# Kernel optimization log

Hardware: AMD Instinct MI355X
Metric: run time of the kernel (lower is better)

Reference implementation:

```python
"""One inference step of a 4-layer hybrid causal decoder trunk, run for a prompt group and a sample group that share every parameter array.

Layer l (sandwich RMSNorm around every sub-layer; post-norm output added to the residual):
  x += 0.5 * post(SwiGLU_a(pre(x)))                          (macaron half-step FFN #1)
  even l: x += post(W_out[ B*conv3(C*h) | pool_mix(u) ])     (A short gated conv || B multi-scale pooling)
          with [h | C | B | u] = W_in pre(x)  (one combined input projection)
  odd  l: x += post(W_o SWA_GQA_sinks(pre(x)))               (C: sliding-window GQA, T5 relative bias, sinks)
  x += 0.5 * post(SwiGLU_b(pre(x)))                          (macaron half-step FFN #2)

Inputs:
  x_prompt   (BATCH, SEQ, D_MODEL)          positions 0..SEQ-1
  x_sample   (DEC_BATCH, DEC_SEQ, D_MODEL)  positions PAST_LEN..PAST_LEN+DEC_SEQ-1
  state_conv (N_EVEN, DEC_BATCH, CONV_K-1, D_CONV)       last 2 conv-input rows (C*h) per even layer
  state_pool (N_EVEN, DEC_BATCH, POOL_CTX, D_POOL)       last 15 pooling-input rows (u) per even layer
  cache_k    (N_ODD, DEC_BATCH, KV_BUF, N_KV_HEADS, HEAD_DIM)  last KV_BUF keys per odd layer
  cache_v    (N_ODD, DEC_BATCH, KV_BUF, N_KV_HEADS, HEAD_DIM)  last KV_BUF values per odd layer
  followed by the weights.

Returns (y_prompt, y_sample,
         conv_prompt (N_EVEN, BATCH, 2, D_CONV), pool_prompt (N_EVEN, BATCH, 15, D_POOL),
         k_prompt (N_ODD, BATCH, KV_BUF, N_KV_HEADS, HEAD_DIM), v_prompt (same),
         conv_sample (N_EVEN, DEC_BATCH, 2, D_CONV), pool_sample (N_EVEN, DEC_BATCH, 15, D_POOL),
         k_sample (N_ODD, DEC_BATCH, KV_BUF, N_KV_HEADS, HEAD_DIM), v_sample (same))
with y_prompt (BATCH, SEQ, D_MODEL) and y_sample (DEC_BATCH, DEC_SEQ, D_MODEL).
"""
import math
import jax, jax.numpy as jnp
from jax import lax

D_MODEL = 2048
BATCH = 4
SEQ = 2048
DEPTH = 4
DEC_BATCH = 32
DEC_SEQ = 8
PAST_LEN = 16384

N_EVEN = (DEPTH + 1) // 2
N_ODD = DEPTH // 2
D_FF = ((8 * D_MODEL // 3 + 127) // 128) * 128
D_CONV = D_MODEL // 2
CONV_K = 3
D_POOL = D_MODEL // 2
POOL_WINDOWS = (2, 4, 8, 16)
N_POOL_GROUPS = len(POOL_WINDOWS)
POOL_GW = D_POOL // N_POOL_GROUPS
POOL_CTX = max(POOL_WINDOWS) - 1
HEAD_DIM = 64
N_HEADS = D_MODEL // HEAD_DIM
N_KV_HEADS = N_HEADS // 8
GQ = N_HEADS // N_KV_HEADS
WINDOW = 128
BLOCK = WINDOW
KV_BUF = min(WINDOW, PAST_LEN)
ATTN_SCALE = HEAD_DIM ** -0.5
N_BUCKETS = 32
MAX_DISTANCE = 128
EPS = 1e-6
NEG = -1e30


def rms_norm(x, g):
    xf = x.astype(jnp.float32)
    y = xf * lax.rsqrt(jnp.mean(xf * xf, axis=-1, keepdims=True) + EPS)
    return (y * g.astype(jnp.float32)).astype(x.dtype)


def swiglu(x, w_in, w_out):
    gate, up = jnp.split(x @ w_in, 2, axis=-1)
    return (jax.nn.silu(gate) * up) @ w_out


def short_conv(v, ctx, w):
    L = v.shape[1]
    ext = jnp.concatenate([ctx.astype(v.dtype), v], axis=1)
    y = w[0] * ext[:, 0:L]
    for k in range(1, CONV_K):
        y = y + w[k] * ext[:, k:k + L]
    return y, ext[:, -(CONV_K - 1):]


def pool_mix(u, ctx, p0, w_grp, scale):
    N, L, _ = u.shape
    ext = jnp.concatenate([ctx.astype(u.dtype), u], axis=1)
    extf = ext.astype(jnp.float32)
    cs = jnp.concatenate([jnp.zeros((N, 1, D_POOL), jnp.float32), jnp.cumsum(extf, axis=1)], axis=1)
    end = cs[:, POOL_CTX + 1:POOL_CTX + 1 + L]
    pos = p0 + jnp.arange(L)
    uf = u.astype(jnp.float32)
    outs = []
    for gi, w in enumerate(POOL_WINDOWS):
        c0, c1 = gi * POOL_GW, (gi + 1) * POOL_GW
        start = cs[:, POOL_CTX + 1 - w:POOL_CTX + 1 - w + L, c0:c1]
        cnt = jnp.minimum(w, pos + 1).astype(jnp.float32)[None, :, None]
        outs.append((end[..., c0:c1] - start) / cnt - uf[..., c0:c1])
    d = jnp.stack(outs, axis=2).astype(u.dtype)
    y = jnp.einsum('nlgc,gcd->nlgd', d, w_grp).reshape(N, L, D_POOL)
    return y * scale, ext[:, -POOL_CTX:]


def t5_bucket(dist):
    max_exact = N_BUCKETS // 2
    n = jnp.maximum(dist, 0)
    ratio = jnp.log(jnp.maximum(n, 1).astype(jnp.float32) / max_exact) / math.log(MAX_DISTANCE / max_exact)
    large = jnp.minimum(max_exact + (ratio * (N_BUCKETS - max_exact)).astype(jnp.int32), N_BUCKETS - 1)
    return jnp.where(n < max_exact, n, large)


def sink_attend(q, k, v, dist, valid, sinks, rel_bias):
    Qn, Sn = dist.shape
    s = jnp.einsum('nbqkgd,nbskd->nbkgqs', q, k, preferred_element_type=jnp.float32) * ATTN_SCALE
    bias = rel_bias[t5_bucket(dist)].astype(jnp.float32)
    s = s + bias.transpose(2, 0, 1).reshape(N_KV_HEADS, GQ, Qn, Sn)
    s = jnp.where(valid[None, :, None, None], s, NEG)
    sink = sinks.astype(jnp.float32).reshape(N_KV_HEADS, GQ)[:, :, None, None]
    m = jnp.maximum(jnp.max(s, axis=-1, keepdims=True), sink)
    p = jnp.exp(s - m)
    p = p / (jnp.sum(p, axis=-1, keepdims=True) + jnp.exp(sink - m))
    return jnp.einsum('nbkgqs,nbskd->nbqkgd', p.astype(v.dtype), v)


def attn_prompt(q, k, v, sinks, rel_bias):
    N, L = q.shape[:2]
    nb = L // BLOCK
    qb = q.reshape(N, nb, BLOCK, N_KV_HEADS, GQ, HEAD_DIM)

    def band(t):
        tb = t.reshape(N, nb, BLOCK, N_KV_HEADS, HEAD_DIM)
        prev = jnp.concatenate([jnp.zeros_like(tb[:, :1]), tb[:, :-1]], axis=1)
        return jnp.concatenate([prev, tb], axis=2)

    qi = jnp.arange(BLOCK)[:, None]
    sj = jnp.arange(2 * BLOCK)[None, :]
    dist = BLOCK + qi - sj
    blk = jnp.arange(nb)[:, None, None]
    valid = (dist >= 0) & (dist <= WINDOW) & ((blk - 1) * BLOCK + sj >= 0)
    o = sink_attend(qb, band(k), band(v), dist, valid, sinks, rel_bias)
    return o.reshape(N, L, N_HEADS * HEAD_DIM)


def attn_sample(q, k, v, k_ctx, v_ctx, sinks, rel_bias):
    N, L = q.shape[:2]
    W = k_ctx.shape[1]
    kk = jnp.concatenate([k_ctx.astype(k.dtype), k], axis=1)
    vv = jnp.concatenate([v_ctx.astype(v.dtype), v], axis=1)
    qi = jnp.arange(L)[:, None]
    sj = jnp.arange(W + L)[None, :]
    dist = qi + W - sj
    valid = ((dist >= 0) & (dist <= WINDOW))[None]
    o = sink_attend(q.reshape(N, 1, L, N_KV_HEADS, GQ, HEAD_DIM), kk[:, None], vv[:, None],
                    dist, valid, sinks, rel_bias)
    return o.reshape(N, L, N_HEADS * HEAD_DIM), kk[:, -W:], vv[:, -W:]


def _trunk(x, conv_ctx, pool_ctx, k_ctx, v_ctx, p0, prompt, norm_g, w_ffn_in, w_ffn_out,
           w_mix_in, conv_w, pool_w, pool_scale, w_mix_out, w_qkv, w_o, attn_sinks, rel_bias):
    new_conv, new_pool, new_k, new_v = [], [], [], []
    for i in range(DEPTH):
        g = norm_g[i]
        x = x + 0.5 * rms_norm(swiglu(rms_norm(x, g[0]), w_ffn_in[i, 0], w_ffn_out[i, 0]), g[1])
        h = rms_norm(x, g[2])
        j = i // 2
        if i % 2 == 0:
            z = h @ w_mix_in[j]
            hc, gc, gb, u = jnp.split(z, [D_CONV, 2 * D_CONV, 3 * D_CONV], axis=-1)
            yc, cc = short_conv(gc * hc, conv_ctx[j], conv_w[j])
            yp, pc = pool_mix(u, pool_ctx[j], p0, pool_w[j], pool_scale[j])
            mix = jnp.concatenate([gb * yc, yp], axis=-1) @ w_mix_out[j]
            new_conv.append(cc)
            new_pool.append(pc)
        else:
            n, l = h.shape[:2]
            q, k, v = jnp.split(h @ w_qkv[j], [N_HEADS * HEAD_DIM, (N_HEADS + N_KV_HEADS) * HEAD_DIM], axis=-1)
            k = k.reshape(n, l, N_KV_HEADS, HEAD_DIM)
            v = v.reshape(n, l, N_KV_HEADS, HEAD_DIM)
            if prompt:
                att = attn_prompt(q, k, v, attn_sinks[j], rel_bias)
                kc, vc = k[:, -KV_BUF:], v[:, -KV_BUF:]
            else:
                att, kc, vc = attn_sample(q, k, v, k_ctx[j], v_ctx[j], attn_sinks[j], rel_bias)
            mix = att @ w_o[j]
            new_k.append(kc)
            new_v.append(vc)
        x = x + rms_norm(mix, g[3])
        x = x + 0.5 * rms_norm(swiglu(rms_norm(x, g[4]), w_ffn_in[i, 1], w_ffn_out[i, 1]), g[5])
    return x, jnp.stack(new_conv), jnp.stack(new_pool), jnp.stack(new_k), jnp.stack(new_v)


def setup_inputs(seed: int = 0) -> dict:
    key = jax.random.key(seed)
    ks = jax.random.split(key, 18)

    def nrm(k, shape, scale):
        return jax.random.normal(k, shape, jnp.float32) * scale

    return {
        "x_prompt": nrm(ks[0], (BATCH, SEQ, D_MODEL), 1.0),
        "x_sample": nrm(ks[1], (DEC_BATCH, DEC_SEQ, D_MODEL), 1.0),
        "state_conv": nrm(ks[2], (N_EVEN, DEC_BATCH, CONV_K - 1, D_CONV), 1.0),
        "state_pool": nrm(ks[3], (N_EVEN, DEC_BATCH, POOL_CTX, D_POOL), 1.0),
        "cache_k": nrm(ks[4], (N_ODD, DEC_BATCH, KV_BUF, N_KV_HEADS, HEAD_DIM), 1.0),
        "cache_v": nrm(ks[5], (N_ODD, DEC_BATCH, KV_BUF, N_KV_HEADS, HEAD_DIM), 1.0),
        "norm_g": 1.0 + nrm(ks[6], (DEPTH, 6, D_MODEL), 0.05),
        "w_ffn_in": nrm(ks[7], (DEPTH, 2, D_MODEL, 2 * D_FF), D_MODEL ** -0.5),
        "w_ffn_out": nrm(ks[8], (DEPTH, 2, D_FF, D_MODEL), D_FF ** -0.5),
        "w_mix_in": nrm(ks[9], (N_EVEN, D_MODEL, 3 * D_CONV + D_POOL), D_MODEL ** -0.5),
        "conv_w": nrm(ks[10], (N_EVEN, CONV_K, D_CONV), CONV_K ** -0.5),
        "pool_w": nrm(ks[11], (N_EVEN, N_POOL_GROUPS, POOL_GW, POOL_GW), POOL_GW ** -0.5),
        "pool_scale": 1.0 + nrm(ks[12], (N_EVEN, D_POOL), 0.1),
        "w_mix_out": nrm(ks[13], (N_EVEN, D_CONV + D_POOL, D_MODEL), (D_CONV + D_POOL) ** -0.5),
        "w_qkv": nrm(ks[14], (N_ODD, D_MODEL, (N_HEADS + 2 * N_KV_HEADS) * HEAD_DIM), D_MODEL ** -0.5),
        "w_o": nrm(ks[15], (N_ODD, N_HEADS * HEAD_DIM, D_MODEL), (N_HEADS * HEAD_DIM) ** -0.5),
        "attn_sinks": nrm(ks[16], (N_ODD, N_HEADS), 0.5),
        "rel_bias": nrm(ks[17], (N_BUCKETS, N_HEADS), 0.5),
    }


def reference(x_prompt, x_sample, state_conv, state_pool, cache_k, cache_v, norm_g, w_ffn_in,
              w_ffn_out, w_mix_in, conv_w, pool_w, pool_scale, w_mix_out, w_qkv, w_o,
              attn_sinks, rel_bias):
    nbp = x_prompt.shape[0]
    conv0 = jnp.zeros((N_EVEN, nbp, CONV_K - 1, D_CONV), x_prompt.dtype)
    pool0 = jnp.zeros((N_EVEN, nbp, POOL_CTX, D_POOL), x_prompt.dtype)
    y_prompt, conv_p, pool_p, k_p, v_p = _trunk(
        x_prompt, conv0, pool0, None, None, 0, True, norm_g, w_ffn_in, w_ffn_out,
        w_mix_in, conv_w, pool_w, pool_scale, w_mix_out, w_qkv, w_o, attn_sinks, rel_bias)
    y_sample, conv_s, pool_s, k_s, v_s = _trunk(
        x_sample, state_conv, state_pool, cache_k, cache_v, PAST_LEN, False, norm_g, w_ffn_in,
        w_ffn_out, w_mix_in, conv_w, pool_w, pool_scale, w_mix_out, w_qkv, w_o, attn_sinks, rel_bias)
    return (y_prompt, y_sample, conv_p, pool_p, k_p, v_p, conv_s, pool_s, k_s, v_s)
```

## Files before the change

kernel.hip:

```cpp
#include <hip/hip_runtime.h>
#include <cstdio>
#include <cstdint>

#define LAS __attribute__((address_space(3)))
#define GAS __attribute__((address_space(1)))

namespace pg8 {
typedef unsigned short bf16_t;
typedef short bf16x8 __attribute__((ext_vector_type(8)));
typedef float f32x4 __attribute__((ext_vector_type(4)));
typedef float f32x2 __attribute__((ext_vector_type(2)));
typedef unsigned u32x4 __attribute__((ext_vector_type(4)));
constexpr int BM = 256, BK = 64, HALF = 128, HTB = HALF * BK * 2, STAGE_BYTES = 8 * HTB, NXCD = 8, WGM = 8;

__host__ __device__ __forceinline__ int lds_byte(int r, int c) { const int st = (r >> 4) * 2 + (c >> 5), rr = r & 15, cc = c & 31, ob = rr * 64 + cc * 2; return st * 1024 + (ob ^ (((ob >> 9) & 1) << 5)); }
__host__ __device__ __forceinline__ void stage_rc(int b, int& R, int& C) { const int st = b / 1024, sb = b % 1024, swz = sb ^ (((sb >> 9) & 1) << 5); R = (st >> 1) * 16 + swz / 64; C = (st & 1) * 32 + (swz % 64) / 2; }
__host__ __device__ __forceinline__ int perm32(int rho) { const int n = rho >> 4, i = rho & 15; return 8 * (i >> 2) + 4 * n + (i & 3); }

struct Unit { int pm, pn; };
struct Gemm { const bf16_t* A; const bf16_t* Bt; int K, lda, ldb; size_t a_pm, a_pn, b_pn, b_pm; };
__device__ __forceinline__ Gemm plain_gemm(const bf16_t* A, const bf16_t* Bt, int K, int lda, int ldb) { return Gemm{A, Bt, K, lda, ldb, (size_t)BM * lda * 2, 0, (size_t)BM * ldb * 2, 0}; }

struct StaticOrder {
    int nM, nN, nwg, G, c;
// ... 15 lines not shown
    float* C; int ldc;
    __device__ __forceinline__ void operator()(const f32x4 (&acc)[2][2][4][2], const Unit& u, int wr, int wc, int fr, int fq) const {
        const int row0 = u.pm * BM + wr * 64 + fr, col0 = u.pn * BM + wc * 32 + 4 * fq;
#pragma unroll
        for (int ai = 0; ai < 2; ++ai)
#pragma unroll
            for (int m = 0; m < 4; ++m) { float* rowp = C + (size_t)(row0 + ai * HALF + m * 16) * ldc + col0;
#pragma unroll
                for (int bj = 0; bj < 2; ++bj)
#pragma unroll
                    for (int n = 0; n < 2; ++n) *(f32x4*)(rowp + bj * HALF + n * 16) = acc[ai][bj][m][n]; }
    }
};
struct EpiBf16S {
    static constexpr bool PERM = true, AFTER_DRAIN = false;
    bf16_t* O; int ldc; const float* scale; int col_off;
    __device__ __forceinline__ void operator()(const f32x4 (&acc)[2][2][4][2], const Unit& u, int wr, int wc, int fr, int fq) const {
        const int row0 = u.pm * BM + wr * 64 + fr; const int col0 = u.pn * BM + wc * 32 + 8 * fq;
        f32x4 sv[2][2];
#pragma unroll
        for (int bj = 0; bj < 2; ++bj)
#pragma unroll
            for (int n = 0; n < 2; ++n) sv[bj][n] = scale ? *(const f32x4*)(scale + col0 + bj * HALF + 4 * n) : (f32x4){1.f, 1.f, 1.f, 1.f};
#pragma unroll
        for (int ai = 0; ai < 2; ++ai)
#pragma unroll
            for (int m = 0; m < 4; ++m) { bf16_t* rowp = O + (size_t)(row0 + ai * HALF + m * 16) * ldc + col_off + col0;
#pragma unroll
                for (int bj = 0; bj < 2; ++bj) { const f32x4 v0 = acc[ai][bj][m][0] * sv[bj][0], v1 = acc[ai][bj][m][1] * sv[bj][1];
                    u32x4 w; w.x = cvt_pk_bf16(v0[0], v0[1]); w.y = cvt_pk_bf16(v0[2], v0[3]); w.z = cvt_pk_bf16(v1[0], v1[1]); w.w = cvt_pk_bf16(v1[2], v1[3]);
                    *(u32x4*)(rowp + bj * HALF) = w; } }
    }
};
__device__ __forceinline__ f32x2 silu_mul2(f32x2 g, f32x2 u) {
    const f32x2 t = g * u, a = g * -1.44269504089f;
    f32x2 e; e.x = __builtin_amdgcn_exp2f(a.x); e.y = __builtin_amdgcn_exp2f(a.y);
    const f32x2 d = e + 1.0f;
    f32x2 r; r.x = __builtin_amdgcn_rcpf(d.x); r.y = __builtin_amdgcn_rcpf(d.y);
    return t * r;
}
struct EpiSwiGLU {
    static constexpr bool PERM = true, AFTER_DRAIN = false;
    bf16_t* O; int ldc;
    __device__ __forceinline__ void operator()(const f32x4 (&acc)[2][2][4][2], const Unit& u, int wr, int wc, int fr, int fq) const {
        const int row0 = u.pm * BM + wr * 64 + fr; const int col0 = u.pn * HALF + wc * 32 + 8 * fq;
#pragma unroll
        for (int ai = 0; ai < 2; ++ai)
#pragma unroll
            for (int m = 0; m < 4; ++m) { bf16_t* rowp = O + (size_t)(row0 + ai * HALF + m * 16) * ldc + col0;
                const f32x4 g0 = acc[ai][0][m][0], g1 = acc[ai][0][m][1], u0 = acc[ai][1][m][0], u1 = acc[ai][1][m][1];
                const f32x2 a = silu_mul2((f32x2){g0[0], g0[1]}, (f32x2){u0[0], u0[1]}), b = silu_mul2((f32x2){g0[2], g0[3]}, (f32x2){u0[2], u0[3]});
                const f32x2 c = silu_mul2((f32x2){g1[0], g1[1]}, (f32x2){u1[0], u1[1]}), d = silu_mul2((f32x2){g1[2], g1[3]}, (f32x2){u1[2], u1[3]});
                u32x4 w; w.x = cvt_pk_bf16(a.x, a.y); w.y = cvt_pk_bf16(b.x, b.y); w.z = cvt_pk_bf16(c.x, c.y); w.w = cvt_pk_bf16(d.x, d.y);
                *(u32x4*)rowp = w; }
    }
};

template <class Epi, class Sched, bool ALIGN_EPI = false, bool SP2 = false>
__device__ __forceinline__ void gemm_phase(LAS unsigned char* lds, const Gemm g, const Sched& S, const Epi& E) {
    int tid = threadIdx.x; asm volatile("" : "+v"(tid));
    const int wid = __builtin_amdgcn_readfirstlane(tid >> 6), lane = tid & 63, wr = wid >> 2, wc = wid & 3, fr = lane & 15, fq = lane >> 4;
    const int K = g.K, nt = K / BK;
    unsigned voffA[2], voffB[2];
#pragma unroll
    for (int i = 0; i < 2; ++i) { int R, C; stage_rc(tid * 16 + i * 8192, R, C); const int Rb = Epi::PERM ? ((R & ~31) + perm32(R & 31)) : R;
// ... 121 lines not shown
constexpr int CONV_PER_IDLE_WAVE = 6;
constexpr int D = 2048, MP = 8192, MS = 256, M = MP + MS, DFF = 5504, NFF = 2 * DFF, NMIX = 4096, NQKV = 2560, DCV = 1024;
constexpr int DFFP = 5632;
constexpr int KSL_FFN = 512, KSL_MIX = 256;
constexpr int NSL_FFN = DFFP / KSL_FFN, NSL_MIX = D / KSL_MIX;
constexpr int SEQ = 2048, NB = 4, DB = 32, DS = 8, NHEAD = 32, NKVH = 4, HD = 64, KVB = 128, PCTX = 15;
constexpr float EPS = 1e-6f;
constexpr float LOG2E = 1.4426950408889634f;

constexpr size_t O_Y = 0, O_CONVP = (size_t)M * D, O_POOLP = O_CONVP + 2 * NB * 2 * DCV, O_KP = O_POOLP + 2 * NB * PCTX * DCV, O_VP = O_KP + 2 * NB * KVB * 256,
                 O_CONVS = O_VP + 2 * NB * KVB * 256, O_POOLS = O_CONVS + 2 * DB * 2 * DCV, O_KS = O_POOLS + 2 * DB * PCTX * DCV, O_VS = O_KS + 2 * DB * KVB * 256, O_END = O_VS + 2 * DB * KVB * 256;
static_assert(O_END == 23273472, "output size");

constexpr size_t MiB = 1u << 20;
constexpr size_t WS_CTL = 0, CTL_ZERO_BYTES = 1 * MiB;
constexpr size_t WS_HB = 2 * MiB;
constexpr size_t WS_ACT = 36 * MiB;
constexpr size_t WS_Y = 128 * MiB;
constexpr size_t WS_Z = 194 * MiB;
constexpr size_t WS_CAT = 260 * MiB;
constexpr size_t WS_DP = 294 * MiB;
constexpr size_t WS_YP = 312 * MiB;
constexpr size_t WS_W = 360 * MiB;
constexpr size_t SZ_FFNIN = (size_t)NFF * D, SZ_FFNOUT = (size_t)D * DFFP, SZ_MIXIN = (size_t)NMIX * D, SZ_MIXOUT = (size_t)D * D, SZ_QKV = (size_t)NQKV * D, SZ_WO = (size_t)D * D, SZ_POOLW = 4 * 256 * 256;
constexpr size_t WO_FFNIN = 0, WO_FFNOUT = WO_FFNIN + 8 * SZ_FFNIN, WO_MIXIN = WO_FFNOUT + 8 * SZ_FFNOUT, WO_MIXOUT = WO_MIXIN + 2 * SZ_MIXIN, WO_QKV = WO_MIXOUT + 2 * SZ_MIXOUT,
                 WO_WO = WO_QKV + 2 * SZ_QKV, WO_POOLW = WO_WO + 2 * SZ_WO, WO_END = WO_POOLW + 2 * SZ_POOLW;
constexpr size_t WS_END = WS_W + WO_END * 2;
static_assert(WS_HB + (size_t)M * D * 2 <= WS_ACT && WS_ACT + (size_t)M * DFFP * 2 <= WS_Y && WS_Y + (size_t)M * D * 4 <= WS_Z && WS_Z + (size_t)M * NMIX * 2 <= WS_CAT && WS_CAT + (size_t)M * D * 2 <= WS_DP && WS_DP + (size_t)M * DCV * 2 <= WS_YP && WS_YP + (size_t)NSL_FFN * 256 * D * 4 <= WS_W, "ws map");
constexpr int CW_BAR = 4096;

// ... 65 lines not shown
        } else {
            XB_SPIN(xb_ld(&bar[XB_XGEN(bx)]) == gen, bar);
            __builtin_amdgcn_fence(__ATOMIC_ACQUIRE, "agent");
            asm volatile("s_waitcnt vmcnt(0)" ::: "memory");
        }
    }
    __syncthreads();
}

__device__ __forceinline__ float wave_sum(float v) {
#pragma unroll
    for (int o = 1; o < 64; o <<= 1) v += __shfl_xor(v, o);
    return v;
}

__device__ __forceinline__ void tr_item(const float* __restrict__ src, int sld, bf16* __restrict__ dst, int K  , int k0, LAS float* scr, int lane) {
    const GAS float* s = (const GAS float*)src + (size_t)(k0 + (lane >> 4)) * sld + (lane & 15) * 4;
    f32x4 v[16];
#pragma unroll
    for (int it = 0; it < 16; ++it) v[it] = *(const GAS f32x4*)(s + (size_t)(4 * it) * sld);
#pragma unroll
    for (int it = 0; it < 16; ++it) { LAS float* w = scr + ((lane >> 4) + 4 * it) * 65 + (lane & 15) * 4; w[0] = v[it].x; w[1] = v[it].y; w[2] = v[it].z; w[3] = v[it].w; }
    LDS_WAIT(); asm volatile("" ::: "memory");
    const int c = lane >> 3, n1 = lane & 7;
#pragma unroll
    for (int jj = 0; jj < 8; ++jj) { const int n = n1 + 8 * jj; const LAS float* r = scr + (8 * c) * 65 + n;
        v4u o; o.x = pk2(r[0], r[65]); o.y = pk2(r[2 * 65], r[3 * 65]); o.z = pk2(r[4 * 65], r[5 * 65]); o.w = pk2(r[6 * 65], r[7 * 65]);
        *(GAS v4u*)(dst + (size_t)n * K + k0 + 8 * c) = o; }
    LDS_WAIT(); asm volatile("" ::: "memory");
}

struct Args { const float* in[18]; float* out; unsigned char* ws; };
typedef const __attribute__((address_space(4))) Args CArgs;
__device__ __forceinline__ CArgs* fresh_args() { CArgs* p = (CArgs*)__builtin_amdgcn_kernarg_segment_ptr(); asm volatile("" : "+s"(p)); return p; }

// ... 8 lines not shown
}
__device__ __forceinline__ void conv_item(CArgs* ap, int it, LAS float* scr, int lane) {
    bf16* W = (bf16*)(ap->ws + WS_W);
    int l = 2 * (it / CI_PAIR), r = it % CI_PAIR; if (r >= CI_EVEN) { r -= CI_EVEN; l += 1; }
    const int odd = l & 1, j = l >> 1;
    int hl = 2 * l, kind;
    if (r < CI_FFNIN) kind = 0;
    else if ((r -= CI_FFNIN) < CI_FFNOUT) kind = 1;
    else if ((r -= CI_FFNOUT) < (odd ? CI_QKV : CI_MIXIN)) kind = odd ? 3 : 2;
    else if ((r -= (odd ? CI_QKV : CI_MIXIN)) < (odd ? 0 : CI_POOLW)) kind = 4;
    else if ((r -= (odd ? 0 : CI_POOLW)) < CI_SQ) kind = odd ? 6 : 5;
    else if ((r -= CI_SQ) < CI_FFNIN) { kind = 0; hl += 1; }
    else { r -= CI_FFNIN; kind = 1; hl += 1; }
    if (kind == 0) { constexpr int nbn = NFF / 64; const int kb = r / nbn, nb = r % nbn;
        const int n0 = nb * 64, tile = n0 >> 8, w = n0 & 255, scol = (w < 128) ? tile * 128 + w : DFF + tile * 128 + (w - 128);
        tr_item(ap->in[7] + (size_t)hl * D * NFF + scol, NFF, W + WO_FFNIN + (size_t)hl * SZ_FFNIN + (size_t)n0 * D, D, kb * 64, scr, lane); }
    else if (kind == 1) { constexpr int nbn = D / 64; const int kb = r / nbn, nb = r % nbn;
        tr_item(ap->in[8] + (size_t)hl * DFF * D + nb * 64, D, W + WO_FFNOUT + (size_t)hl * SZ_FFNOUT + (size_t)(nb * 64) * DFFP, DFFP, kb * 64, scr, lane); }
    else if (kind == 2) { constexpr int nbn = NMIX / 64; const int kb = r / nbn, nb = r % nbn;
        tr_item(ap->in[9] + (size_t)j * D * NMIX + nb * 64, NMIX, W + WO_MIXIN + (size_t)j * SZ_MIXIN + (size_t)(nb * 64) * D, D, kb * 64, scr, lane); }
    else if (kind == 3) { constexpr int nbn = NQKV / 64; const int kb = r / nbn, nb = r % nbn;
        tr_item(ap->in[14] + (size_t)j * D * NQKV + nb * 64, NQKV, W + WO_QKV + (size_t)j * SZ_QKV + (size_t)(nb * 64) * D, D, kb * 64, scr, lane); }
    else if (kind == 4) { const int mat = j * 4 + (r >> 4), rr = r & 15, kb = rr >> 2, nb = rr & 3;
        tr_item(ap->in[11] + (size_t)mat * 65536 + nb * 64, 256, W + WO_POOLW + (size_t)mat * 65536 + (size_t)(nb * 64) * 256, 256, kb * 64, scr, lane); }
    else { constexpr int nbn = D / 64; const int kb = r / nbn, nb = r % nbn;
        if (kind == 5) tr_item(ap->in[13] + (size_t)j * D * D + nb * 64, D, W + WO_MIXOUT + (size_t)j * SZ_MIXOUT + (size_t)(nb * 64) * D, D, kb * 64, scr, lane);
        else tr_item(ap->in[15] + (size_t)j * D * D + nb * 64, D, W + WO_WO + (size_t)j * SZ_WO + (size_t)(nb * 64) * D, D, kb * 64, scr, lane); }
}
__device__ __forceinline__ void conv_range(CArgs* ap, LAS unsigned char* lds, int lo, int hi, int w, int nworkers, int wave, int lane) {
    LAS float* scr = (LAS float*)(lds + wave * 16640);
    for (int it = lo + w; it < hi; it += nworkers) conv_item(ap, it, scr, lane);
}

__device__ __forceinline__ void prologue(CArgs* ap, LAS unsigned char* lds, int gw, int NGW, int wave, int lane) {
    struct { const float* in[18]; float* out; unsigned char* ws; } a;
    a.in[0] = ap->in[0]; a.in[1] = ap->in[1]; a.in[6] = ap->in[6]; a.out = ap->out; a.ws = ap->ws;
    bf16* W = (bf16*)(a.ws + WS_W);
    for (int r = gw * 4 + (lane >> 4); r < 8 * D + M; r += NGW * 4) {
        bf16* p = r < 8 * D ? W + WO_FFNOUT + (size_t)r * DFFP + DFF : (bf16*)(a.ws + WS_ACT) + (size_t)(r - 8 * D) * DFFP + DFF;
        *(GAS v4u*)(p + (lane & 15) * 8) = (v4u){0u, 0u, 0u, 0u}; }
    const GAS f32x4* g4 = (const GAS f32x4*)a.in[6];
    for (int row = gw; row < M; row += NGW) {
        const float* xr = row < MP ? a.in[0] + (size_t)row * D : a.in[1] + (size_t)(row - MP) * D;
        const GAS f32x4* x4 = (const GAS f32x4*)xr + lane;
        f32x4 v[8]; float ss = 0.f;
#pragma unroll
        for (int j = 0; j < 8; ++j) { v[j] = x4[64 * j]; ss += (v[j].x * v[j].x + v[j].y * v[j].y) + (v[j].z * v[j].z + v[j].w * v[j].w); }
        const float rs = 1.0f / sqrtf(wave_sum(ss) * (1.f / D) + EPS);
        GAS f32x4* xo = (GAS f32x4*)(a.out + (size_t)row * D) + lane;
        GAS v2u* ho = (GAS v2u*)((bf16*)(a.ws + WS_HB) + (size_t)row * D) + lane;
#pragma unroll
        for (int j = 0; j < 8; ++j) { xo[64 * j] = v[j]; const f32x4 g = g4[lane + 64 * j];
            v2u o; o.x = pk2(v[j].x * rs * g.x, v[j].y * rs * g.y); o.y = pk2(v[j].z * rs * g.z, v[j].w * rs * g.w); ho[64 * j] = o; }
    }
}

__device__ __forceinline__ void norm_row(f32x4 (&y)[8], float* X, bf16* HB, float sc, const GAS f32x4* ga4, const GAS f32x4* gb4, int row, int lane) {
    GAS f32x4* x4 = (GAS f32x4*)(X + (size_t)row * D) + lane;
    f32x4 x[8]; float ss = 0.f;
#pragma unroll
    for (int j = 0; j < 8; ++j) x[j] = x4[64 * j];
#pragma unroll
    for (int j = 0; j < 8; ++j) ss += (y[j].x * y[j].x + y[j].y * y[j].y) + (y[j].z * y[j].z + y[j].w * y[j].w);
    const float r1 = sc / sqrtf(wave_sum(ss) * (1.f / D) + EPS);
    float s2 = 0.f;
#pragma unroll
    for (int j = 0; j < 8; ++j) { const f32x4 g = ga4[lane + 64 * j]; x[j] = x[j] + y[j] * g * r1; x4[64 * j] = x[j];
        s2 += (x[j].x * x[j].x + x[j].y * x[j].y) + (x[j].z * x[j].z + x[j].w * x[j].w); }
    if (gb4) {
        const float r2 = 1.0f / sqrtf(wave_sum(s2) * (1.f / D) + EPS);
        GAS v2u* ho = (GAS v2u*)(HB + (size_t)row * D) + lane;
#pragma unroll
        for (int j = 0; j < 8; ++j) { const f32x4 g = gb4[lane + 64 * j];
            v2u o; o.x = pk2(x[j].x * r2 * g.x, x[j].y * r2 * g.y); o.y = pk2(x[j].z * r2 * g.z, x[j].w * r2 * g.w); ho[64 * j] = o; }
    }
}
template <int NSL>
__device__ __forceinline__ void norm_phase(const bf16* Y, const float* YP, float* X, bf16* HB, float sc, const float* ga, const float* gb, int gw, int NGW, int lane) {
    const GAS f32x4* ga4 = (const GAS f32x4*)ga; const GAS f32x4* gb4 = (const GAS f32x4*)gb;
    if ((gw & 7) == 0) {
        for (int r = gw >> 3; r < MS; r += (NGW >> 3)) {
            const GAS f32x4* p4 = (const GAS f32x4*)(YP + (size_t)r * D) + lane;
            f32x4 y[8];
#pragma unroll
            for (int j = 0; j < 8; ++j) { f32x4 pv[NSL];
#pragma unroll
                for (int i = 0; i < NSL; ++i) pv[i] = p4[(size_t)i * (256 * D / 4) + 64 * j];
                f32x4 a = pv[0];
#pragma unroll
                for (int i = 1; i < NSL; ++i) a = a + pv[i];
                y[j] = a; }
            norm_row(y, X, HB, sc, ga4, gb4, MP + r, lane);
        }
    }
    for (int row = gw; row < MP; row += NGW) {
        const GAS v2u* y2 = (const GAS v2u*)(Y + (size_t)row * D) + lane;
        f32x4 y[8];
#pragma unroll
        for (int j = 0; j < 8; ++j) { const v2u w = y2[64 * j]; y[j] = (f32x4){bf_lo(w.x), bf_hi(w.x), bf_lo(w.y), bf_hi(w.y)}; }
        norm_row(y, X, HB, sc, ga4, gb4, row, lane);
    }
}

__device__ __forceinline__ unsigned ldz(const bf16* Zb, unsigned off) { return *(const GAS unsigned*)((const GAS char*)Zb + off); }
__device__ __forceinline__ void convpool_phase(CArgs* ap, int j, int bid, int G, int tid) {
    const bf16* Z = (const bf16*)(ap->ws + WS_Z); bf16* CAT = (bf16*)(ap->ws + WS_CAT); bf16* DP = (bf16*)(ap->ws + WS_DP);
    const int c = 2 * tid, gi = tid >> 7, w = 2 << gi;
    const float* cw = ap->in[10] + (size_t)j * 3 * DCV + c;
    const f32x2 w0 = *(const f32x2*)cw, w1 = *(const f32x2*)(cw + DCV), w2 = *(const f32x2*)(cw + 2 * DCV);
    float* out = ap->out;
    for (int u = bid; u < 256 + DB; u += G) {
        if (u < 256) {
            const int b = u >> 6, t0 = (u & 63) * 32; const int rb = b * SEQ;
            const bf16* Zb = Z + (size_t)rb * NMIX; bf16* Cb = CAT + (size_t)rb * D; bf16* Db = DP + (size_t)rb * DCV;
            f32x2 vm2 = {0.f, 0.f}, vm1 = {0.f, 0.f}, S = {0.f, 0.f};
// ... 200 lines not shown

    int cursor = 0;
#define ENSURE(need) do { const int need_ = (need); if (cursor < need_) { FRESH_TID(); conv_range(fresh_args(), lds, cursor, need_, gw_, NGW, wave_, lane_); cursor = need_; } } while (0)
#define IDLE_CONV(first_idle, per_wave) do { if (cursor < IT_TOTAL) { const int nid_ = G - (first_idle); int hi_ = cursor + nid_ * NWAVES * (per_wave); if (hi_ > IT_TOTAL) hi_ = IT_TOTAL; \
        if (bid >= (first_idle)) { FRESH_TID(); conv_range(fresh_args(), lds, cursor, hi_, (bid - (first_idle)) * NWAVES + wave_, nid_ * NWAVES, wave_, lane_); } cursor = hi_; } } while (0)
    prologue(ap0, lds, gw, NGW, wave, lane);
    ENSURE(conv_seg_start(0, 1));
    GRID_BAR();

    for (int hl = 0; hl < 8; ++hl) {
        const int l = hl >> 1, f = hl & 1, j = l >> 1;
        const bool odd = (l & 1) != 0;
        {
            CArgs* ap = fresh_args(); unsigned char* ws = ap->ws;
            const pg8::Gemm g = pg8::plain_gemm((const bf16*)(ws + WS_HB), (const bf16*)(ws + WS_W) + WO_FFNIN + (size_t)hl * SZ_FFNIN, D, D, D); pg8::StaticOrder S; S.init(M, NFF, G, bid);
            pg8::EpiSwiGLU E{(bf16*)(ws + WS_ACT), DFFP};
            pg8::gemm_phase<pg8::EpiSwiGLU, pg8::StaticOrder, true, true>(lds, g, S, E);
        }
        IDLE_CONV((M / 256) * (NFF / 256) % G == 0 ? G : (M / 256) * (NFF / 256) % G, 7);
        ENSURE(conv_seg_start(l, f ? 7 : 2));
        GRID_BAR();
        {
            CArgs* ap = fresh_args(); unsigned char* ws = ap->ws;
            const bf16* Wo_ = (const bf16*)(ws + WS_W) + WO_FFNOUT + (size_t)hl * SZ_FFNOUT;
            { const pg8::Gemm g = pg8::plain_gemm((const bf16*)(ws + WS_ACT), Wo_, DFF, DFFP, DFFP); pg8::StaticOrder S; S.init(MP, D, G, bid);
              pg8::EpiBf16S E{(bf16*)(ws + WS_Y), D, nullptr, 0};
              pg8::gemm_phase<pg8::EpiBf16S, pg8::StaticOrder, true, true>(lds, g, S, E); }
            { const pg8::Gemm g{(const bf16*)(ws + WS_ACT) + (size_t)MP * DFFP, Wo_, KSL_FFN, DFFP, DFFP, KSL_FFN * 2, 0, (size_t)256 * DFFP * 2, KSL_FFN * 2}; pg8::StaticOrder S; S.init(NSL_FFN * 256, D, G, bid);
              pg8::EpiF32 E{(float*)(ws + WS_YP), D};
              pg8::gemm_phase<pg8::EpiF32, pg8::StaticOrder, true, true>(lds, g, S, E); }
        }
        GRID_BAR();
        {
            CArgs* ap = fresh_args(); unsigned char* ws = ap->ws; const float* NG = ap->in[6];
            const float* ga = NG + (size_t)(l * 6 + (f ? 5 : 1)) * D;
            const float* gb = f == 0 ? NG + (size_t)(l * 6 + 2) * D : (l < 3 ? NG + (size_t)((l + 1) * 6) * D : nullptr);
            FRESH_TID();
            norm_phase<NSL_FFN>((const bf16*)(ws + WS_Y), (const float*)(ws + WS_YP), ap->out, (bf16*)(ws + WS_HB), 0.5f, ga, gb, gw_, NGW, lane_);
        }
        ENSURE(f == 0 ? conv_seg_start(l, 3) : (l < 3 ? conv_seg_start(l + 1, 1) : IT_TOTAL));
        GRID_BAR();
        if (f == 0) {
            {
                CArgs* ap = fresh_args(); unsigned char* ws = ap->ws;
                const int N = odd ? NQKV : NMIX; const bf16* W = (const bf16*)(ws + WS_W);
                const pg8::Gemm g = pg8::plain_gemm((const bf16*)(ws + WS_HB), odd ? W + WO_QKV + (size_t)j * SZ_QKV : W + WO_MIXIN + (size_t)j * SZ_MIXIN, D, D, D); pg8::StaticOrder S; S.init(M, N, G, bid);
                pg8::EpiBf16S E{(bf16*)(ws + WS_Z), N, nullptr, 0};
                pg8::gemm_phase<pg8::EpiBf16S, pg8::StaticOrder, true, true>(lds, g, S, E);
            }
            { const int nu_ = (M / 256) * ((odd ? NQKV : NMIX) / 256); IDLE_CONV(nu_ % G == 0 ? G : nu_ % G, odd ? 5 : 4); }
            ENSURE(conv_seg_start(l, 5));
            GRID_BAR();
            if (odd) {
                FRESH_TID();
                attention_phase(fresh_args(), lds, j, bid, G, tid_, wave_, lane_);
                GRID_BAR();
            } else {
                { FRESH_TID();
                  convpool_phase(fresh_args(), j, bid, G, tid_); }
                GRID_BAR();
                {
                    CArgs* ap = fresh_args(); unsigned char* ws = ap->ws;
                    const pg8::Gemm g{(const bf16*)(ws + WS_DP), (const bf16*)(ws + WS_W) + WO_POOLW + (size_t)j * SZ_POOLW, 256, DCV, 256, (size_t)256 * DCV * 2, 512, (size_t)256 * 256 * 2, 0}; pg8::StaticOrder S; S.init(M, DCV, G, bid);
                    pg8::EpiBf16S E{(bf16*)(ws + WS_CAT), D, ap->in[12] + (size_t)j * DCV, DCV};
                    pg8::gemm_phase<pg8::EpiBf16S, pg8::StaticOrder, true, true>(lds, g, S, E);
                }
                GRID_BAR();
            }
            {
                CArgs* ap = fresh_args(); unsigned char* ws = ap->ws; const bf16* W = (const bf16*)(ws + WS_W);
                const bf16* Wm = odd ? W + WO_WO + (size_t)j * SZ_WO : W + WO_MIXOUT + (size_t)j * SZ_MIXOUT;
                { const pg8::Gemm g = pg8::plain_gemm((const bf16*)(ws + WS_CAT), Wm, D, D, D); pg8::StaticOrder S; S.init(MP, D, G, bid);
                  pg8::EpiBf16S E{(bf16*)(ws + WS_Y), D, nullptr, 0};
                  pg8::gemm_phase<pg8::EpiBf16S, pg8::StaticOrder, true, true>(lds, g, S, E); }
                { const pg8::Gemm g{(const bf16*)(ws + WS_CAT) + (size_t)MP * D, Wm, KSL_MIX, D, D, KSL_MIX * 2, 0, (size_t)256 * D * 2, KSL_MIX * 2}; pg8::StaticOrder S; S.init(NSL_MIX * 256, D, G, bid);
                  pg8::EpiF32 E{(float*)(ws + WS_YP), D};
                  pg8::gemm_phase<pg8::EpiF32, pg8::StaticOrder, true, true>(lds, g, S, E); }
            }
            GRID_BAR();
            {   CArgs* ap = fresh_args(); unsigned char* ws = ap->ws; const float* NG = ap->in[6];
                FRESH_TID();
                norm_phase<NSL_MIX>((const bf16*)(ws + WS_Y), (const float*)(ws + WS_YP), ap->out, (bf16*)(ws + WS_HB), 1.0f, NG + (size_t)(l * 6 + 3) * D, NG + (size_t)(l * 6 + 4) * D, gw_, NGW, lane_); }
            ENSURE(conv_seg_start(l, 6));
            GRID_BAR();
        }
    }
}

extern "C" void kernel_launch(void* const* d_in, const int* in_sizes, int n_in, void* d_out, int out_size, void* d_ws, size_t ws_size, hipStream_t stream) {
    static int grid = 0;
    if (grid == 0) {
        if (n_in != 18 || out_size != (int)O_END || ws_size < WS_END) { fprintf(stderr, "kernel_launch: unexpected shapes (n_in %d, out %d, ws %zu; need ws >= %zu)\n", n_in, out_size, ws_size, (size_t)WS_END); grid = -1; return; }
        int dev = 0, cus = 0, per_cu = 0;
        if (hipGetDevice(&dev) != hipSuccess || hipDeviceGetAttribute(&cus, hipDeviceAttributeMultiprocessorCount, dev) != hipSuccess) { grid = -1; return; }
        if (hipFuncSetAttribute((const void*)mega_fwd, hipFuncAttributeMaxDynamicSharedMemorySize, LDS_BYTES) != hipSuccess) { fprintf(stderr, "kernel_launch: hipFuncSetAttribute failed\n"); grid = -1; return; }
        if (hipOccupancyMaxActiveBlocksPerMultiprocessor(&per_cu, (const void*)mega_fwd, NWAVES * 64, LDS_BYTES) != hipSuccess || per_cu < 1)
            fprintf(stderr, "kernel_launch: occupancy query reports %d\n", per_cu);
// ... 11 lines not shown
```

Measured before the change: 5.638 ms.

## Fold pre-norm gains into weights and apply row rsqrt in GEMM epilogues

Multiplies each pre-norm gain vector into the corresponding input-projection weights (FFN-in, mix-in, QKV) during the in-kernel weight transpose. The norm phases now store only a per-row inverse RMS to a small workspace buffer, and the GEMM epilogues (bf16 and SwiGLU) scale each output row by that value. The residual stream is kept in bf16 in the HB buffer, which also serves directly as the GEMM input, instead of being held as fp32 in the output. Only the final phase writes the fp32 output. This cuts the norm-phase traffic from a separate fp32 residual write plus a normalized bf16 copy down to a single bf16 write, at the cost of bf16 rounding of the residual at every sub-layer.

```diff
diff --git a/kernel.hip b/kernel.hip
--- a/kernel.hip
+++ b/kernel.hip
@@ -53,8 +53,12 @@
 };
 struct EpiBf16S {
     static constexpr bool PERM = true, AFTER_DRAIN = false;
-    bf16_t* O; int ldc; const float* scale; int col_off;
+    bf16_t* O; int ldc; const float* scale; int col_off; const float* rs;
     __device__ __forceinline__ void operator()(const f32x4 (&acc)[2][2][4][2], const Unit& u, int wr, int wc, int fr, int fq) const {
+        float rsv[8];
+        { const GAS float* p = (const GAS float*)rs + (u.pm * BM + wr * 64 + fr);
+#pragma unroll
+          for (int i = 0; i < 8; ++i) rsv[i] = rs ? p[(i >> 2) * HALF + (i & 3) * 16] : 1.0f; }
         const int row0 = u.pm * BM + wr * 64 + fr; const int col0 = u.pn * BM + wc * 32 + 8 * fq;
         f32x4 sv[2][2];
 #pragma unroll
@@ -64,9 +68,9 @@
 #pragma unroll
         for (int ai = 0; ai < 2; ++ai)
 #pragma unroll
-            for (int m = 0; m < 4; ++m) { bf16_t* rowp = O + (size_t)(row0 + ai * HALF + m * 16) * ldc + col_off + col0;
-#pragma unroll
-                for (int bj = 0; bj < 2; ++bj) { const f32x4 v0 = acc[ai][bj][m][0] * sv[bj][0], v1 = acc[ai][bj][m][1] * sv[bj][1];
+            for (int m = 0; m < 4; ++m) { bf16_t* rowp = O + (size_t)(row0 + ai * HALF + m * 16) * ldc + col_off + col0; const float r = rsv[ai * 4 + m];
+#pragma unroll
+                for (int bj = 0; bj < 2; ++bj) { const f32x4 v0 = acc[ai][bj][m][0] * sv[bj][0] * r, v1 = acc[ai][bj][m][1] * sv[bj][1] * r;
                     u32x4 w; w.x = cvt_pk_bf16(v0[0], v0[1]); w.y = cvt_pk_bf16(v0[2], v0[3]); w.z = cvt_pk_bf16(v1[0], v1[1]); w.w = cvt_pk_bf16(v1[2], v1[3]);
                     *(u32x4*)(rowp + bj * HALF) = w; } }
     }
@@ -80,14 +84,19 @@
 }
 struct EpiSwiGLU {
     static constexpr bool PERM = true, AFTER_DRAIN = false;
-    bf16_t* O; int ldc;
+    bf16_t* O; int ldc; const float* rs;
     __device__ __forceinline__ void operator()(const f32x4 (&acc)[2][2][4][2], const Unit& u, int wr, int wc, int fr, int fq) const {
+        float rsv[8];
+        { const GAS float* p = (const GAS float*)rs + (u.pm * BM + wr * 64 + fr);
+#pragma unroll
+          for (int i = 0; i < 8; ++i) rsv[i] = p[(i >> 2) * HALF + (i & 3) * 16]; }
         const int row0 = u.pm * BM + wr * 64 + fr; const int col0 = u.pn * HALF + wc * 32 + 8 * fq;
 #pragma unroll
         for (int ai = 0; ai < 2; ++ai)
 #pragma unroll
             for (int m = 0; m < 4; ++m) { bf16_t* rowp = O + (size_t)(row0 + ai * HALF + m * 16) * ldc + col0;
-                const f32x4 g0 = acc[ai][0][m][0], g1 = acc[ai][0][m][1], u0 = acc[ai][1][m][0], u1 = acc[ai][1][m][1];
+                const float r = rsv[ai * 4 + m];
+                const f32x4 g0 = acc[ai][0][m][0] * r, g1 = acc[ai][0][m][1] * r, u0 = acc[ai][1][m][0] * r, u1 = acc[ai][1][m][1] * r;
                 const f32x2 a = silu_mul2((f32x2){g0[0], g0[1]}, (f32x2){u0[0], u0[1]}), b = silu_mul2((f32x2){g0[2], g0[3]}, (f32x2){u0[2], u0[3]});
                 const f32x2 c = silu_mul2((f32x2){g1[0], g1[1]}, (f32x2){u1[0], u1[1]}), d = silu_mul2((f32x2){g1[2], g1[3]}, (f32x2){u1[2], u1[3]});
                 u32x4 w; w.x = cvt_pk_bf16(a.x, a.y); w.y = cvt_pk_bf16(b.x, b.y); w.z = cvt_pk_bf16(c.x, c.y); w.w = cvt_pk_bf16(d.x, d.y);
@@ -239,6 +248,7 @@
 
 constexpr size_t MiB = 1u << 20;
 constexpr size_t WS_CTL = 0, CTL_ZERO_BYTES = 1 * MiB;
+constexpr size_t WS_RS = 1 * MiB;
 constexpr size_t WS_HB = 2 * MiB;
 constexpr size_t WS_ACT = 36 * MiB;
 constexpr size_t WS_Y = 128 * MiB;
@@ -334,11 +344,14 @@
     return v;
 }
 
-__device__ __forceinline__ void tr_item(const float* __restrict__ src, int sld, bf16* __restrict__ dst, int K  , int k0, LAS float* scr, int lane) {
+__device__ __forceinline__ void tr_item(const float* __restrict__ src, int sld, bf16* __restrict__ dst, int K  , int k0, LAS float* scr, int lane, const float* gain = nullptr  ) {
     const GAS float* s = (const GAS float*)src + (size_t)(k0 + (lane >> 4)) * sld + (lane & 15) * 4;
     f32x4 v[16];
 #pragma unroll
     for (int it = 0; it < 16; ++it) v[it] = *(const GAS f32x4*)(s + (size_t)(4 * it) * sld);
+    if (gain) {
+#pragma unroll
+        for (int it = 0; it < 16; ++it) v[it] = v[it] * gain[k0 + (lane >> 4) + 4 * it]; }
 #pragma unroll
     for (int it = 0; it < 16; ++it) { LAS float* w = scr + ((lane >> 4) + 4 * it) * 65 + (lane & 15) * 4; w[0] = v[it].x; w[1] = v[it].y; w[2] = v[it].z; w[3] = v[it].w; }
     LDS_WAIT(); asm volatile("" ::: "memory");
@@ -377,13 +390,13 @@
     else { r -= CI_FFNIN; kind = 1; hl += 1; }
     if (kind == 0) { constexpr int nbn = NFF / 64; const int kb = r / nbn, nb = r % nbn;
         const int n0 = nb * 64, tile = n0 >> 8, w = n0 & 255, scol = (w < 128) ? tile * 128 + w : DFF + tile * 128 + (w - 128);
-        tr_item(ap->in[7] + (size_t)hl * D * NFF + scol, NFF, W + WO_FFNIN + (size_t)hl * SZ_FFNIN + (size_t)n0 * D, D, kb * 64, scr, lane); }
+        tr_item(ap->in[7] + (size_t)hl * D * NFF + scol, NFF, W + WO_FFNIN + (size_t)hl * SZ_FFNIN + (size_t)n0 * D, D, kb * 64, scr, lane, ap->in[6] + (size_t)((hl >> 1) * 6 + ((hl & 1) ? 4 : 0)) * D); }
     else if (kind == 1) { constexpr int nbn = D / 64; const int kb = r / nbn, nb = r % nbn;
         tr_item(ap->in[8] + (size_t)hl * DFF * D + nb * 64, D, W + WO_FFNOUT + (size_t)hl * SZ_FFNOUT + (size_t)(nb * 64) * DFFP, DFFP, kb * 64, scr, lane); }
     else if (kind == 2) { constexpr int nbn = NMIX / 64; const int kb = r / nbn, nb = r % nbn;
-        tr_item(ap->in[9] + (size_t)j * D * NMIX + nb * 64, NMIX, W + WO_MIXIN + (size_t)j * SZ_MIXIN + (size_t)(nb * 64) * D, D, kb * 64, scr, lane); }
+        tr_item(ap->in[9] + (size_t)j * D * NMIX + nb * 64, NMIX, W + WO_MIXIN + (size_t)j * SZ_MIXIN + (size_t)(nb * 64) * D, D, kb * 64, scr, lane, ap->in[6] + (size_t)(l * 6 + 2) * D); }
     else if (kind == 3) { constexpr int nbn = NQKV / 64; const int kb = r / nbn, nb = r % nbn;
-        tr_item(ap->in[14] + (size_t)j * D * NQKV + nb * 64, NQKV, W + WO_QKV + (size_t)j * SZ_QKV + (size_t)(nb * 64) * D, D, kb * 64, scr, lane); }
+        tr_item(ap->in[14] + (size_t)j * D * NQKV + nb * 64, NQKV, W + WO_QKV + (size_t)j * SZ_QKV + (size_t)(nb * 64) * D, D, kb * 64, scr, lane, ap->in[6] + (size_t)(l * 6 + 2) * D); }
     else if (kind == 4) { const int mat = j * 4 + (r >> 4), rr = r & 15, kb = rr >> 2, nb = rr & 3;
         tr_item(ap->in[11] + (size_t)mat * 65536 + nb * 64, 256, W + WO_POOLW + (size_t)mat * 65536 + (size_t)(nb * 64) * 256, 256, kb * 64, scr, lane); }
     else { constexpr int nbn = D / 64; const int kb = r / nbn, nb = r % nbn;
@@ -402,7 +415,6 @@
     for (int r = gw * 4 + (lane >> 4); r < 8 * D + M; r += NGW * 4) {
         bf16* p = r < 8 * D ? W + WO_FFNOUT + (size_t)r * DFFP + DFF : (bf16*)(a.ws + WS_ACT) + (size_t)(r - 8 * D) * DFFP + DFF;
         *(GAS v4u*)(p + (lane & 15) * 8) = (v4u){0u, 0u, 0u, 0u}; }
-    const GAS f32x4* g4 = (const GAS f32x4*)a.in[6];
     for (int row = gw; row < M; row += NGW) {
         const float* xr = row < MP ? a.in[0] + (size_t)row * D : a.in[1] + (size_t)(row - MP) * D;
         const GAS f32x4* x4 = (const GAS f32x4*)xr + lane;
@@ -410,37 +422,39 @@
 #pragma unroll
         for (int j = 0; j < 8; ++j) { v[j] = x4[64 * j]; ss += (v[j].x * v[j].x + v[j].y * v[j].y) + (v[j].z * v[j].z + v[j].w * v[j].w); }
         const float rs = 1.0f / sqrtf(wave_sum(ss) * (1.f / D) + EPS);
-        GAS f32x4* xo = (GAS f32x4*)(a.out + (size_t)row * D) + lane;
+        if (lane == 0) ((float*)(a.ws + WS_RS))[row] = rs;
         GAS v2u* ho = (GAS v2u*)((bf16*)(a.ws + WS_HB) + (size_t)row * D) + lane;
 #pragma unroll
-        for (int j = 0; j < 8; ++j) { xo[64 * j] = v[j]; const f32x4 g = g4[lane + 64 * j];
-            v2u o; o.x = pk2(v[j].x * rs * g.x, v[j].y * rs * g.y); o.y = pk2(v[j].z * rs * g.z, v[j].w * rs * g.w); ho[64 * j] = o; }
-    }
-}
-
-__device__ __forceinline__ void norm_row(f32x4 (&y)[8], float* X, bf16* HB, float sc, const GAS f32x4* ga4, const GAS f32x4* gb4, int row, int lane) {
-    GAS f32x4* x4 = (GAS f32x4*)(X + (size_t)row * D) + lane;
+        for (int j = 0; j < 8; ++j) { v2u o; o.x = pk2(v[j].x, v[j].y); o.y = pk2(v[j].z, v[j].w); ho[64 * j] = o; }
+    }
+}
+
+__device__ __forceinline__ void norm_row(f32x4 (&y)[8], bf16* XB, float* RS, float* yout, float sc, const GAS f32x4* ga4, int row, int lane) {
+    GAS v2u* x2 = (GAS v2u*)(XB + (size_t)row * D) + lane;
     f32x4 x[8]; float ss = 0.f;
 #pragma unroll
-    for (int j = 0; j < 8; ++j) x[j] = x4[64 * j];
+    for (int j = 0; j < 8; ++j) { const v2u w = x2[64 * j]; x[j] = (f32x4){bf_lo(w.x), bf_hi(w.x), bf_lo(w.y), bf_hi(w.y)}; }
 #pragma unroll
     for (int j = 0; j < 8; ++j) ss += (y[j].x * y[j].x + y[j].y * y[j].y) + (y[j].z * y[j].z + y[j].w * y[j].w);
     const float r1 = sc / sqrtf(wave_sum(ss) * (1.f / D) + EPS);
     float s2 = 0.f;
 #pragma unroll
-    for (int j = 0; j < 8; ++j) { const f32x4 g = ga4[lane + 64 * j]; x[j] = x[j] + y[j] * g * r1; x4[64 * j] = x[j];
+    for (int j = 0; j < 8; ++j) { const f32x4 g = ga4[lane + 64 * j]; x[j] = x[j] + y[j] * g * r1;
         s2 += (x[j].x * x[j].x + x[j].y * x[j].y) + (x[j].z * x[j].z + x[j].w * x[j].w); }
-    if (gb4) {
+    if (yout) {
+        GAS f32x4* o4 = (GAS f32x4*)(yout + (size_t)row * D) + lane;
+#pragma unroll
+        for (int j = 0; j < 8; ++j) o4[64 * j] = x[j];
+    } else {
+#pragma unroll
+        for (int j = 0; j < 8; ++j) { v2u o; o.x = pk2(x[j].x, x[j].y); o.y = pk2(x[j].z, x[j].w); x2[64 * j] = o; }
         const float r2 = 1.0f / sqrtf(wave_sum(s2) * (1.f / D) + EPS);
-        GAS v2u* ho = (GAS v2u*)(HB + (size_t)row * D) + lane;
-#pragma unroll
-        for (int j = 0; j < 8; ++j) { const f32x4 g = gb4[lane + 64 * j];
-            v2u o; o.x = pk2(x[j].x * r2 * g.x, x[j].y * r2 * g.y); o.y = pk2(x[j].z * r2 * g.z, x[j].w * r2 * g.w); ho[64 * j] = o; }
+        if (lane == 0) RS[row] = r2;
     }
 }
 template <int NSL>
-__device__ __forceinline__ void norm_phase(const bf16* Y, const float* YP, float* X, bf16* HB, float sc, const float* ga, const float* gb, int gw, int NGW, int lane) {
-    const GAS f32x4* ga4 = (const GAS f32x4*)ga; const GAS f32x4* gb4 = (const GAS f32x4*)gb;
+__device__ __forceinline__ void norm_phase(const bf16* Y, const float* YP, bf16* XB, float* RS, float* yout, float sc, const float* ga, int gw, int NGW, int lane) {
+    const GAS f32x4* ga4 = (const GAS f32x4*)ga;
     if ((gw & 7) == 0) {
         for (int r = gw >> 3; r < MS; r += (NGW >> 3)) {
             const GAS f32x4* p4 = (const GAS f32x4*)(YP + (size_t)r * D) + lane;
@@ -453,7 +467,7 @@
 #pragma unroll
                 for (int i = 1; i < NSL; ++i) a = a + pv[i];
                 y[j] = a; }
-            norm_row(y, X, HB, sc, ga4, gb4, MP + r, lane);
+            norm_row(y, XB, RS, yout, sc, ga4, MP + r, lane);
         }
     }
     for (int row = gw; row < MP; row += NGW) {
@@ -461,7 +475,7 @@
         f32x4 y[8];
 #pragma unroll
         for (int j = 0; j < 8; ++j) { const v2u w = y2[64 * j]; y[j] = (f32x4){bf_lo(w.x), bf_hi(w.x), bf_lo(w.y), bf_hi(w.y)}; }
-        norm_row(y, X, HB, sc, ga4, gb4, row, lane);
+        norm_row(y, XB, RS, yout, sc, ga4, row, lane);
     }
 }
 
@@ -692,7 +706,7 @@
         {
             CArgs* ap = fresh_args(); unsigned char* ws = ap->ws;
             const pg8::Gemm g = pg8::plain_gemm((const bf16*)(ws + WS_HB), (const bf16*)(ws + WS_W) + WO_FFNIN + (size_t)hl * SZ_FFNIN, D, D, D); pg8::StaticOrder S; S.init(M, NFF, G, bid);
-            pg8::EpiSwiGLU E{(bf16*)(ws + WS_ACT), DFFP};
+            pg8::EpiSwiGLU E{(bf16*)(ws + WS_ACT), DFFP, (const float*)(ws + WS_RS)};
             pg8::gemm_phase<pg8::EpiSwiGLU, pg8::StaticOrder, true, true>(lds, g, S, E);
         }
         IDLE_CONV((M / 256) * (NFF / 256) % G == 0 ? G : (M / 256) * (NFF / 256) % G, 7);
@@ -702,7 +716,7 @@
             CArgs* ap = fresh_args(); unsigned char* ws = ap->ws;
             const bf16* Wo_ = (const bf16*)(ws + WS_W) + WO_FFNOUT + (size_t)hl * SZ_FFNOUT;
             { const pg8::Gemm g = pg8::plain_gemm((const bf16*)(ws + WS_ACT), Wo_, DFF, DFFP, DFFP); pg8::StaticOrder S; S.init(MP, D, G, bid);
-              pg8::EpiBf16S E{(bf16*)(ws + WS_Y), D, nullptr, 0};
+              pg8::EpiBf16S E{(bf16*)(ws + WS_Y), D, nullptr, 0, nullptr};
               pg8::gemm_phase<pg8::EpiBf16S, pg8::StaticOrder, true, true>(lds, g, S, E); }
             { const pg8::Gemm g{(const bf16*)(ws + WS_ACT) + (size_t)MP * DFFP, Wo_, KSL_FFN, DFFP, DFFP, KSL_FFN * 2, 0, (size_t)256 * DFFP * 2, KSL_FFN * 2}; pg8::StaticOrder S; S.init(NSL_FFN * 256, D, G, bid);
               pg8::EpiF32 E{(float*)(ws + WS_YP), D};
@@ -712,9 +726,8 @@
         {
             CArgs* ap = fresh_args(); unsigned char* ws = ap->ws; const float* NG = ap->in[6];
             const float* ga = NG + (size_t)(l * 6 + (f ? 5 : 1)) * D;
-            const float* gb = f == 0 ? NG + (size_t)(l * 6 + 2) * D : (l < 3 ? NG + (size_t)((l + 1) * 6) * D : nullptr);
             FRESH_TID();
-            norm_phase<NSL_FFN>((const bf16*)(ws + WS_Y), (const float*)(ws + WS_YP), ap->out, (bf16*)(ws + WS_HB), 0.5f, ga, gb, gw_, NGW, lane_);
+            norm_phase<NSL_FFN>((const bf16*)(ws + WS_Y), (const float*)(ws + WS_YP), (bf16*)(ws + WS_HB), (float*)(ws + WS_RS), hl == 7 ? ap->out : nullptr, 0.5f, ga, gw_, NGW, lane_);
         }
         ENSURE(f == 0 ? conv_seg_start(l, 3) : (l < 3 ? conv_seg_start(l + 1, 1) : IT_TOTAL));
         GRID_BAR();
@@ -723,7 +736,7 @@
                 CArgs* ap = fresh_args(); unsigned char* ws = ap->ws;
                 const int N = odd ? NQKV : NMIX; const bf16* W = (const bf16*)(ws + WS_W);
                 const pg8::Gemm g = pg8::plain_gemm((const bf16*)(ws + WS_HB), odd ? W + WO_QKV + (size_t)j * SZ_QKV : W + WO_MIXIN + (size_t)j * SZ_MIXIN, D, D, D); pg8::StaticOrder S; S.init(M, N, G, bid);
-                pg8::EpiBf16S E{(bf16*)(ws + WS_Z), N, nullptr, 0};
+                pg8::EpiBf16S E{(bf16*)(ws + WS_Z), N, nullptr, 0, (const float*)(ws + WS_RS)};
                 pg8::gemm_phase<pg8::EpiBf16S, pg8::StaticOrder, true, true>(lds, g, S, E);
             }
             { const int nu_ = (M / 256) * ((odd ? NQKV : NMIX) / 256); IDLE_CONV(nu_ % G == 0 ? G : nu_ % G, odd ? 5 : 4); }
@@ -740,7 +753,7 @@
                 {
                     CArgs* ap = fresh_args(); unsigned char* ws = ap->ws;
                     const pg8::Gemm g{(const bf16*)(ws + WS_DP), (const bf16*)(ws + WS_W) + WO_POOLW + (size_t)j * SZ_POOLW, 256, DCV, 256, (size_t)256 * DCV * 2, 512, (size_t)256 * 256 * 2, 0}; pg8::StaticOrder S; S.init(M, DCV, G, bid);
-                    pg8::EpiBf16S E{(bf16*)(ws + WS_CAT), D, ap->in[12] + (size_t)j * DCV, DCV};
+                    pg8::EpiBf16S E{(bf16*)(ws + WS_CAT), D, ap->in[12] + (size_t)j * DCV, DCV, nullptr};
                     pg8::gemm_phase<pg8::EpiBf16S, pg8::StaticOrder, true, true>(lds, g, S, E);
                 }
                 GRID_BAR();
@@ -749,7 +762,7 @@
                 CArgs* ap = fresh_args(); unsigned char* ws = ap->ws; const bf16* W = (const bf16*)(ws + WS_W);
                 const bf16* Wm = odd ? W + WO_WO + (size_t)j * SZ_WO : W + WO_MIXOUT + (size_t)j * SZ_MIXOUT;
                 { const pg8::Gemm g = pg8::plain_gemm((const bf16*)(ws + WS_CAT), Wm, D, D, D); pg8::StaticOrder S; S.init(MP, D, G, bid);
-                  pg8::EpiBf16S E{(bf16*)(ws + WS_Y), D, nullptr, 0};
+                  pg8::EpiBf16S E{(bf16*)(ws + WS_Y), D, nullptr, 0, nullptr};
                   pg8::gemm_phase<pg8::EpiBf16S, pg8::StaticOrder, true, true>(lds, g, S, E); }
                 { const pg8::Gemm g{(const bf16*)(ws + WS_CAT) + (size_t)MP * D, Wm, KSL_MIX, D, D, KSL_MIX * 2, 0, (size_t)256 * D * 2, KSL_MIX * 2}; pg8::StaticOrder S; S.init(NSL_MIX * 256, D, G, bid);
                   pg8::EpiF32 E{(float*)(ws + WS_YP), D};
@@ -758,7 +771,7 @@
             GRID_BAR();
             {   CArgs* ap = fresh_args(); unsigned char* ws = ap->ws; const float* NG = ap->in[6];
                 FRESH_TID();
-                norm_phase<NSL_MIX>((const bf16*)(ws + WS_Y), (const float*)(ws + WS_YP), ap->out, (bf16*)(ws + WS_HB), 1.0f, NG + (size_t)(l * 6 + 3) * D, NG + (size_t)(l * 6 + 4) * D, gw_, NGW, lane_); }
+                norm_phase<NSL_MIX>((const bf16*)(ws + WS_Y), (const float*)(ws + WS_YP), (bf16*)(ws + WS_HB), (float*)(ws + WS_RS), nullptr, 1.0f, NG + (size_t)(l * 6 + 3) * D, gw_, NGW, lane_); }
             ENSURE(conv_seg_start(l, 6));
             GRID_BAR();
         }
```

Measured after the change: 5.471 ms. -3.0%, faster.
